# Performance work log

Measured on AMD Instinct MI355X. Metric: run time of the kernel, lower is better.

The kernel has to match this reference:

```python
"""Two layers of a hybrid decoder trunk with parallel gated token mixers.

Input  x: (BATCH, SEQ, D_MODEL) float32 residual stream.
Output  : (BATCH, SEQ, D_MODEL) residual stream after DEPTH layers (meta tokens dropped).

Per layer:
  h = RMSNorm(x)
  one combined input projection h @ w_in -> columns split into
    [MLA c_q latent | MLA c_kv latent | MLA shared rotary key |
     stick-breaking q,k,v | differential q(2 maps),k(2 maps),v | 3 gate logits]
  branch A: multi-head latent attention (low-rank q/kv, decoupled rotary key, QK-norm)
  branch B: stick-breaking attention (no softmax, no positions, strictly causal)
  branch C: differential attention (two softmax maps, learned lambda, rotary, QK-norm)
  each branch -> D_MODEL via its row block of w_branch, merged by per-channel sigmoid
  gates (one per branch), then one output projection w_out; residual add.
  then RMSNorm -> squared-ReLU MLP (4*D_MODEL) -> residual add.
Sixteen learned meta tokens are prepended (positions 0..15). The sequence is left-padded
with BLOCK - N_META masked slots so the meta tokens fill query block 0 alone and the real
tokens start on a block boundary; padded slots are never visible as keys.
"""
import math
import jax, jax.numpy as jnp
from jax import lax

D_MODEL = 1024
BATCH = 4
SEQ = 4096
DEPTH = 2

N_META = 16
BLOCK = 128
PAD = BLOCK - N_META
ROPE_THETA = 10000.0
NORM_EPS = 1e-6
MASK_VALUE = -1e30

MLA_HEADS = 8
MLA_Q_LORA = 256
MLA_KV_LORA = 128
MLA_NOPE = 64
MLA_ROPE = 32
MLA_V = 64
MLA_QK = MLA_NOPE + MLA_ROPE
SB_HEADS = 8
SB_HEAD_DIM = 64
DIFF_HEADS = 4
DIFF_HEAD_DIM = 64
DIFF_V_DIM = 2 * DIFF_HEAD_DIM
N_BRANCHES = 3
MLA_OUT = MLA_HEADS * MLA_V
SB_OUT = SB_HEADS * SB_HEAD_DIM
DIFF_QK = DIFF_HEADS * 2 * DIFF_HEAD_DIM
DIFF_OUT = DIFF_HEADS * DIFF_V_DIM
BRANCH_WIDTH = MLA_OUT + SB_OUT + DIFF_OUT
D_FF = 4 * D_MODEL
IN_SIZES = (MLA_Q_LORA, MLA_KV_LORA, MLA_ROPE,
            SB_OUT, SB_OUT, SB_OUT,
            DIFF_QK, DIFF_QK, DIFF_OUT,
            N_BRANCHES * D_MODEL)
IN_COLS = sum(IN_SIZES)


def _split_cols(t, sizes):
    outs, off = [], 0
    for s in sizes:
        outs.append(t[..., off:off + s])
        off += s
    return outs


def _rmsnorm(x, g):
    x32 = x.astype(jnp.float32)
    y = x32 * lax.rsqrt(jnp.mean(x32 * x32, axis=-1, keepdims=True) + NORM_EPS)
    return (y * g.astype(jnp.float32)).astype(x.dtype)


def _rope(x, pos):
    d = x.shape[-1]
    half = d // 2
    inv_freq = jnp.exp(-math.log(ROPE_THETA) * (2.0 * jnp.arange(half, dtype=jnp.float32) / d))
    ang = pos.astype(jnp.float32)[:, None] * inv_freq[None, :]
    cos = jnp.cos(ang).astype(x.dtype)
    sin = jnp.sin(ang).astype(x.dtype)
    x1, x2 = x[..., :half], x[..., half:]
    return jnp.concatenate([x1 * cos - x2 * sin, x1 * sin + x2 * cos], axis=-1)


def _heads(t, n_heads):
    b, p, _ = t.shape
    return t.reshape(b, p, n_heads, -1).transpose(0, 2, 1, 3)


def _to_blocks(t):
    b, h, p, d = t.shape
    return t.reshape(b, h, p // BLOCK, BLOCK, d).transpose(2, 0, 1, 3, 4)


def _from_blocks(o):
    nb, b, h, blk, d = o.shape
    return o.transpose(1, 0, 3, 2, 4).reshape(b, nb * blk, h * d)


def _scores(qb, k, scale):
    return jnp.einsum('bhqd,bhkd->bhqk', qb, k).astype(jnp.float32) * scale


def _masked_softmax(s, mask):
    return jax.nn.softmax(jnp.where(mask[None, None], s, MASK_VALUE), axis=-1)


def _softmax_attention(q, k, v, scale):
    p_len = q.shape[2]
    kidx = jnp.arange(p_len)
    kvalid = kidx >= PAD

    def block(args):
        qb, qi = args
        mask = (kidx[None, :] <= qi[:, None]) & kvalid[None, :]
        p = _masked_softmax(_scores(qb, k, scale), mask)
        return jnp.einsum('bhqk,bhkd->bhqd', p.astype(v.dtype), v)

    return _from_blocks(lax.map(block, (_to_blocks(q), kidx.reshape(-1, BLOCK))))


def _stick_breaking_attention(q, k, v):
    p_len = q.shape[2]
    scale = q.shape[-1] ** -0.5
    kidx = jnp.arange(p_len)
    kvalid = kidx >= PAD

    def block(args):
        qb, qi = args
        z = _scores(qb, k, scale)
        mask = ((kidx[None, :] < qi[:, None]) & kvalid[None, :])[None, None]
        log_keep = jnp.where(mask, jax.nn.log_sigmoid(-z), 0.0)
        suffix = lax.cumsum(log_keep, axis=3, reverse=True) - log_keep
        a = jnp.where(mask, jnp.exp(jax.nn.log_sigmoid(z) + suffix), 0.0)
        return jnp.einsum('bhqk,bhkd->bhqd', a.astype(v.dtype), v)

    return _from_blocks(lax.map(block, (_to_blocks(q), kidx.reshape(-1, BLOCK))))


def _differential_attention(q1, q2, k1, k2, v, lam):
    p_len = q1.shape[2]
    scale = q1.shape[-1] ** -0.5
    kidx = jnp.arange(p_len)
    kvalid = kidx >= PAD

    def block(args):
        q1b, q2b, qi = args
        mask = (kidx[None, :] <= qi[:, None]) & kvalid[None, :]
        p1 = _masked_softmax(_scores(q1b, k1, scale), mask)
        p2 = _masked_softmax(_scores(q2b, k2, scale), mask)
        w = p1 - lam * p2
        return jnp.einsum('bhqk,bhkd->bhqd', w.astype(v.dtype), v)

    return _from_blocks(lax.map(block, (_to_blocks(q1), _to_blocks(q2), kidx.reshape(-1, BLOCK))))


def setup_inputs(seed: int = 0) -> dict:
    key = jax.random.key(seed)
    ks = jax.random.split(key, 24)
    f32 = jnp.float32

    def nrm(k, shape, scale):
        return jax.random.normal(k, shape, f32) * scale

    def gain(k, shape):
        return 1.0 + 0.02 * jax.random.normal(k, shape, f32)

    return {
        "x": jax.random.normal(ks[0], (BATCH, SEQ, D_MODEL), f32),
        "meta_tokens": nrm(ks[1], (N_META, D_MODEL), 1.0),
        "ln1_g": gain(ks[2], (DEPTH, D_MODEL)),
        "w_in": nrm(ks[3], (DEPTH, D_MODEL, IN_COLS), D_MODEL ** -0.5),
        "mla_cq_norm_g": gain(ks[4], (DEPTH, MLA_Q_LORA)),
        "mla_ckv_norm_g": gain(ks[5], (DEPTH, MLA_KV_LORA)),
        "mla_w_uq": nrm(ks[6], (DEPTH, MLA_Q_LORA, MLA_HEADS * MLA_QK), MLA_Q_LORA ** -0.5),
        "mla_w_ukv": nrm(ks[7], (DEPTH, MLA_KV_LORA, MLA_HEADS * (MLA_NOPE + MLA_V)), MLA_KV_LORA ** -0.5),
        "mla_q_norm_g": gain(ks[8], (DEPTH, MLA_QK)),
        "mla_k_norm_g": gain(ks[9], (DEPTH, MLA_QK)),
        "diff_q_norm_g": gain(ks[10], (DEPTH, DIFF_HEAD_DIM)),
        "diff_k_norm_g": gain(ks[11], (DEPTH, DIFF_HEAD_DIM)),
        "diff_lambda": nrm(ks[12], (DEPTH, 4, DIFF_HEAD_DIM), 0.1),
        "diff_out_norm_g": gain(ks[13], (DEPTH, DIFF_V_DIM)),
        "gate_b": nrm(ks[14], (DEPTH, N_BRANCHES * D_MODEL), 0.02),
        "w_branch": nrm(ks[15], (DEPTH, BRANCH_WIDTH, D_MODEL), MLA_OUT ** -0.5),
        "w_out": nrm(ks[16], (DEPTH, D_MODEL, D_MODEL), D_MODEL ** -0.5),
        "ln2_g": gain(ks[17], (DEPTH, D_MODEL)),
        "w_ff1": nrm(ks[18], (DEPTH, D_MODEL, D_FF), D_MODEL ** -0.5),
        "w_ff2": nrm(ks[19], (DEPTH, D_FF, D_MODEL), D_FF ** -0.5),
    }


def reference(x, meta_tokens, ln1_g, w_in, mla_cq_norm_g, mla_ckv_norm_g, mla_w_uq, mla_w_ukv,
              mla_q_norm_g, mla_k_norm_g, diff_q_norm_g, diff_k_norm_g, diff_lambda,
              diff_out_norm_g, gate_b, w_branch, w_out, ln2_g, w_ff1, w_ff2):
    b, seq, d = x.shape
    pad = jnp.zeros((b, PAD, d), x.dtype)
    meta = jnp.broadcast_to(meta_tokens.astype(x.dtype)[None], (b, N_META, d))
    h_res = jnp.concatenate([pad, meta, x], axis=1)
    p_len = h_res.shape[1]
    pos = jnp.maximum(jnp.arange(p_len) - PAD, 0)

    for layer in range(DEPTH):
        h = _rmsnorm(h_res, ln1_g[layer])
        proj = h @ w_in[layer]
        (c_q, c_kv, k_rope, sb_q, sb_k, sb_v,
         df_q, df_k, df_v, gate_logits) = _split_cols(proj, IN_SIZES)

        q = _heads(_rmsnorm(c_q, mla_cq_norm_g[layer]) @ mla_w_uq[layer], MLA_HEADS)
        kv = _heads(_rmsnorm(c_kv, mla_ckv_norm_g[layer]) @ mla_w_ukv[layer], MLA_HEADS)
        k_nope, v_mla = kv[..., :MLA_NOPE], kv[..., MLA_NOPE:]
        k_r = jnp.broadcast_to(k_rope[:, None], (b, MLA_HEADS, p_len, MLA_ROPE))
        k = jnp.concatenate([k_nope, k_r], axis=-1)
        q = _rmsnorm(q, mla_q_norm_g[layer])
        k = _rmsnorm(k, mla_k_norm_g[layer])
        q = jnp.concatenate([q[..., :MLA_NOPE], _rope(q[..., MLA_NOPE:], pos)], axis=-1)
        k = jnp.concatenate([k[..., :MLA_NOPE], _rope(k[..., MLA_NOPE:], pos)], axis=-1)
        out_a = _softmax_attention(q, k, v_mla, MLA_QK ** -0.5)

        out_b = _stick_breaking_attention(_heads(sb_q, SB_HEADS), _heads(sb_k, SB_HEADS),
                                          _heads(sb_v, SB_HEADS))

        dq = _heads(df_q, DIFF_HEADS)
        dk = _heads(df_k, DIFF_HEADS)
        dv = _heads(df_v, DIFF_HEADS)
        qn, kn = diff_q_norm_g[layer], diff_k_norm_g[layer]
        q1 = _rope(_rmsnorm(dq[..., :DIFF_HEAD_DIM], qn), pos)
        q2 = _rope(_rmsnorm(dq[..., DIFF_HEAD_DIM:], qn), pos)
        k1 = _rope(_rmsnorm(dk[..., :DIFF_HEAD_DIM], kn), pos)
        k2 = _rope(_rmsnorm(dk[..., DIFF_HEAD_DIM:], kn), pos)
        lam_init = 0.8 - 0.6 * math.exp(-0.3 * layer)
        lp = diff_lambda[layer].astype(jnp.float32)
        lam = jnp.exp(jnp.sum(lp[0] * lp[1])) - jnp.exp(jnp.sum(lp[2] * lp[3])) + lam_init
        o_c = _differential_attention(q1, q2, k1, k2, dv, lam)
        o_c = _rmsnorm(o_c.reshape(b, p_len, DIFF_HEADS, DIFF_V_DIM), diff_out_norm_g[layer])
        out_c = (o_c * (1.0 - lam_init)).reshape(b, p_len, DIFF_OUT)

        gates = jax.nn.sigmoid(gate_logits + gate_b[layer]).reshape(b, p_len, N_BRANCHES, d)
        wb_a, wb_b, wb_c = _split_cols(w_branch[layer].T, (MLA_OUT, SB_OUT, DIFF_OUT))
        merged = (gates[:, :, 0] * (out_a @ wb_a.T)
                  + gates[:, :, 1] * (out_b @ wb_b.T)
                  + gates[:, :, 2] * (out_c @ wb_c.T))
        h_res = h_res + merged @ w_out[layer]

        h2 = _rmsnorm(h_res, ln2_g[layer])
        h_res = h_res + jnp.square(jax.nn.relu(h2 @ w_ff1[layer])) @ w_ff2[layer]

    return h_res[:, PAD + N_META:]
```

## Files before the change

kernel.hip:

```cpp
#include <hip/hip_runtime.h>
#include <hip/hip_cooperative_groups.h>
#include <stdint.h>
#include <stdio.h>
namespace cg = cooperative_groups;

typedef unsigned short bf16_t;
typedef short bf16x8 __attribute__((ext_vector_type(8)));
typedef short s16x4 __attribute__((ext_vector_type(4)));
typedef float f32x16 __attribute__((ext_vector_type(16)));
typedef unsigned u32x2 __attribute__((ext_vector_type(2)));
typedef unsigned u32x4 __attribute__((ext_vector_type(4)));
typedef float f32x4 __attribute__((ext_vector_type(4)));
#define DEVI __device__ __forceinline__
#define LAS __attribute__((address_space(3)))
typedef LAS const char* lds_cptr;
typedef __attribute__((address_space(1))) unsigned short gbf16_t;
typedef __attribute__((address_space(1))) float gf32_t;
typedef short v4i16_t __attribute__((ext_vector_type(4)));

constexpr int DM = 1024, NB_ = 4, SEQ = 4096, PLEN = 4224, MROWS = NB_ * PLEN, NQT = 33, PADN = 112, NMETA = 16;
constexpr int IN_COLS = 6560, NMAIN = 3488, PROJ_LD = 3584;
constexpr int C_CQ = 0, C_CKV = 256, C_KR = 384, C_SBQ = 416, C_SBK = 928, C_SBV = 1440, C_DQ = 1952, C_DK = 2464, C_DV = 2976;
constexpr float EPS = 1e-6f, LOG2E = 1.4426950408889634f;
constexpr int NTHREADS = 256;
// ... 191 lines not shown
            v.x *= s; v.y *= s; v.z *= s; v.w *= s;
        }
        float* d = tile + kk * 65 + nn;
        d[0] = v.x; d[1] = v.y; d[2] = v.z; d[3] = v.w;
    }
    __syncthreads();
    {
        const int n = t >> 2, kq = t & 3;
        unsigned pk[8];
#pragma unroll
        for (int j = 0; j < 8; ++j) pk[j] = cvt_pk(tile[(16 * kq + 2 * j) * 65 + n], tile[(16 * kq + 2 * j + 1) * 65 + n]);
        bf16_t* dst = Wt + (size_t)(tn * 64 + n) * Kdst + tk * 64 + 16 * kq;
        *(uint4*)dst = make_uint4(pk[0], pk[1], pk[2], pk[3]);
        *(uint4*)(dst + 8) = make_uint4(pk[4], pk[5], pk[6], pk[7]);
    }
    __syncthreads();
}

DEVI void phase_prep(const Params& p, int layer, char* lds) {
    bf16_t* Wb = (bf16_t*)(p.ws + OFF_W);
    float* tile = (float*)lds;
    const float lam_init = 0.8f - 0.6f * expf(-0.3f * (float)layer);
    struct Job { const float* W; const float* ks; bf16_t* Wt; int ldw, n0, N, Kdst, nt; float kc; };
    Job* jobs = (Job*)(lds + 32768);
    __syncthreads();
    if (p.tid < 10) {
        const int j = p.tid;
        Job jb; jb.n0 = 0; jb.ks = nullptr; jb.kc = 1.f; jb.ldw = 1024; jb.N = 1024; jb.Kdst = 1024;
        if (j == 0) { jb.W = p.w_in + (size_t)layer * DM * IN_COLS; jb.ldw = IN_COLS; jb.N = NMAIN; jb.Wt = Wb + W_IN; jb.ks = p.ln1_g + layer * DM; jb.nt = 56 * 16; }
        else if (j == 1) { jb.W = p.w_in + (size_t)layer * DM * IN_COLS; jb.ldw = IN_COLS; jb.n0 = NMAIN; jb.N = 3072; jb.Wt = Wb + W_GATE; jb.ks = p.ln1_g + layer * DM; jb.nt = 48 * 16; }
        else if (j == 2) { jb.W = p.w_uq + (size_t)layer * 256 * 768; jb.ldw = 768; jb.N = 768; jb.Kdst = 256; jb.Wt = Wb + W_UQ; jb.ks = p.cq_g + layer * 256; jb.nt = 12 * 4; }
        else if (j == 3) { jb.W = p.w_ukv + (size_t)layer * 128 * 1024; jb.Kdst = 128; jb.Wt = Wb + W_UKV; jb.ks = p.ckv_g + layer * 128; jb.nt = 16 * 2; }
        else if (j == 4) { jb.W = p.w_br + (size_t)layer * 1536 * 1024; jb.Kdst = 768; jb.Wt = Wb + W_BA; jb.nt = 16 * 12; }
        else if (j == 5) { jb.W = p.w_br + (size_t)layer * 1536 * 1024 + (size_t)512 * 1024; jb.Kdst = 512; jb.Wt = Wb + W_BB; jb.nt = 16 * 8; }
        else if (j == 6) { jb.W = p.w_br + (size_t)layer * 1536 * 1024 + (size_t)1024 * 1024; jb.Kdst = 512; jb.Wt = Wb + W_BC; jb.ks = p.dout_g + layer * 128; jb.kc = 1.f - lam_init; jb.nt = 16 * 8; }
        else if (j == 7) { jb.W = p.w_out + (size_t)layer * DM * DM; jb.Wt = Wb + W_OUT; jb.nt = 16 * 16; }
        else if (j == 8) { jb.W = p.w_ff1 + (size_t)layer * DM * 4096; jb.ldw = 4096; jb.N = 4096; jb.Wt = Wb + W_FF1; jb.ks = p.ln2_g + layer * DM; jb.nt = 64 * 16; }
        else { jb.W = p.w_ff2 + (size_t)layer * 4096 * DM; jb.Kdst = 4096; jb.Wt = Wb + W_FF2; jb.nt = 16 * 64; }
        jobs[j] = jb;
    }
    __syncthreads();
    int cum = 0;
#pragma unroll 1
    for (int j = 0; j < 10; ++j) {
        const Job jb = jobs[j];
        const int nkt = jb.Kdst / 64, G = (int)gridDim.x;
        const int t0 = ((int)blockIdx.x + G - (cum % G)) % G;
        for (int tt = t0; tt < jb.nt; tt += G) convert_tile(p.tid, jb.W, jb.ldw, jb.n0, jb.N, jb.Wt, jb.Kdst, tt / nkt, tt % nkt, j, jb.ks, jb.kc, tile);
        cum += jb.nt;
    }
    if (blockIdx.x == 0 && p.tid < 64) {
        const int l = p.tid;
        float a = fmaxf(fabsf(p.mq_g[layer * 96 + l]), l < 32 ? fabsf(p.mq_g[layer * 96 + 64 + l]) : 0.f);
        float b = fmaxf(fabsf(p.mk_g[layer * 96 + l]), l < 32 ? fabsf(p.mk_g[layer * 96 + 64 + l]) : 0.f);
        float c = fabsf(p.dq_g[layer * 64 + l]), d = fabsf(p.dk_g[layer * 64 + l]);
        const float* lp = p.dlam + layer * 256;
        float s1 = lp[l] * lp[64 + l], s2 = lp[128 + l] * lp[192 + l];
#pragma unroll
        for (int o = 32; o >= 1; o >>= 1) {
            a = fmaxf(a, __shfl_xor(a, o)); b = fmaxf(b, __shfl_xor(b, o)); c = fmaxf(c, __shfl_xor(c, o)); d = fmaxf(d, __shfl_xor(d, o));
            s1 += __shfl_xor(s1, o); s2 += __shfl_xor(s2, o);
        }
        if (l == 0) {
            float* cs = (float*)(p.ws + OFF_CONST) + layer * 16;
            cs[0] = sqrtf(96.f) * a * b * LOG2E;
            cs[1] = 8.f * c * d * LOG2E;
            cs[2] = expf(s1) - expf(s2) + lam_init;
        }
    }
    if (layer == 0) {
        bf16_t* hb = (bf16_t*)(p.ws + OFF_HB);
        float* part = (float*)(p.ws + OFF_PART);
        const int lane = p.tid & 63, wv = blockIdx.x * 4 + (p.tid >> 6), nwv = gridDim.x * 4;
        for (int m = wv; m < MROWS; m += nwv) {
            f32x4 v[4];
            const int mi = (m - NREAL) & 127;
            const float* src = m < NREAL ? p.x + (size_t)m * DM : (mi >= PADN ? p.meta + (size_t)(mi - PADN) * DM : nullptr);
#pragma unroll
            for (int i = 0; i < 4; ++i) v[i] = src ? *(const f32x4*)(src + lane * 16 + i * 4) : (f32x4){0.f, 0.f, 0.f, 0.f};
            float* dst = rowptr(p, m);
            float s = 0.f;
#pragma unroll
            for (int i = 0; i < 4; ++i) {
                if (dst) *(f32x4*)(dst + lane * 16 + i * 4) = v[i];
                s += v[i].x * v[i].x + v[i].y * v[i].y + v[i].z * v[i].z + v[i].w * v[i].w;
            }
            u32x4 h0 = (u32x4){cvt_pk(v[0].x, v[0].y), cvt_pk(v[0].z, v[0].w), cvt_pk(v[1].x, v[1].y), cvt_pk(v[1].z, v[1].w)};
            u32x4 h1 = (u32x4){cvt_pk(v[2].x, v[2].y), cvt_pk(v[2].z, v[2].w), cvt_pk(v[3].x, v[3].y), cvt_pk(v[3].z, v[3].w)};
            *(u32x4*)(hb + (size_t)m * DM + lane * 16) = h0;
            *(u32x4*)(hb + (size_t)m * DM + lane * 16 + 8) = h1;
            s += __shfl_xor(s, 1); s += __shfl_xor(s, 2);
            if ((lane & 3) == 0) part[(size_t)m * 16 + (lane >> 2)] = s;
        }
    }
}


typedef float f32x4v __attribute__((ext_vector_type(4)));
DEVI int meta_row0(int b) { return NREAL + b * 128 + PADN; }
DEVI void mini_gemm(const int TID, const bf16_t* __restrict__ A, int lda, const bf16_t* __restrict__ Wt, int ldb, int K, float (&v)[4], char* lds) {
    const int lane = TID & 63, w = TID >> 6, r16 = lane & 15, kg = lane >> 4, kq = K >> 2;
    f32x4v acc[4];
#pragma unroll
    for (int cb = 0; cb < 4; ++cb) acc[cb] = (f32x4v){0.f, 0.f, 0.f, 0.f};
    const bf16_t* ap = A + (size_t)r16 * lda + w * kq + kg * 8;
    const bf16_t* bp = Wt + (size_t)r16 * ldb + w * kq + kg * 8;
#pragma unroll 4
    for (int k = 0; k < kq; k += 32) {
        typedef __attribute__((address_space(1))) const bf16x8 gfrag_t;
        const bf16x8 a = *(gfrag_t*)(ap + k);
#pragma unroll
        for (int cb = 0; cb < 4; ++cb) {
            const bf16x8 bb = *(gfrag_t*)(bp + (size_t)(cb * 16) * ldb + k);
            acc[cb] = __builtin_amdgcn_mfma_f32_16x16x32_bf16(a, bb, acc[cb], 0, 0, 0);
        }
    }
    float* red = (float*)lds;
    __syncthreads();
#pragma unroll
    for (int cb = 0; cb < 4; ++cb)
#pragma unroll
        for (int j = 0; j < 4; ++j) red[((w * 4 + cb) * 4 + j) * 64 + lane] = acc[cb][j];
    __syncthreads();
#pragma unroll
    for (int j = 0; j < 4; ++j) v[j] = (red[((0 * 4 + w) * 4 + j) * 64 + lane] + red[((1 * 4 + w) * 4 + j) * 64 + lane]) + (red[((2 * 4 + w) * 4 + j) * 64 + lane] + red[((3 * 4 + w) * 4 + j) * 64 + lane]);
}
DEVI void mini_rinv(const int TID, float* rinv, const float* part, int stride, int n, float div, int m0) {
    __syncthreads();
    if (TID < 16) { float s = 0.f; for (int j = 0; j < n; ++j) s += part[(size_t)(m0 + TID) * stride + j]; rinv[TID] = rsqrtf(s / div + EPS); }
    __syncthreads();
}
DEVI void mini_rowsum(const int TID, float (&sq)[4], char* lds) {
    const int lane = TID & 63, w = TID >> 6;
#pragma unroll
    for (int j = 0; j < 4; ++j) { float x = sq[j]; x += __shfl_xor(x, 1); x += __shfl_xor(x, 2); x += __shfl_xor(x, 4); x += __shfl_xor(x, 8); sq[j] = x; }
    float* red = (float*)lds + 4096;
    __syncthreads();
    if ((lane & 15) == 0) {
#pragma unroll
        for (int j = 0; j < 4; ++j) red[w * 16 + (lane >> 4) * 4 + j] = sq[j];
    }
    __syncthreads();
#pragma unroll
    for (int j = 0; j < 4; ++j) { const int r = (lane >> 4) * 4 + j; sq[j] = (red[r] + red[16 + r]) + (red[32 + r] + red[48 + r]); }
}


DEVI void store_pair_bf16(gbf16_t* base, unsigned o, unsigned pitch, float a, float b, bool odd) {
    const float x = odd ? a : b;
    const float y = __int_as_float(__builtin_amdgcn_mov_dpp(__float_as_int(x), 0xB1, 0xf, 0xf, true));
    const unsigned pk = odd ? cvt_pk(y, b) : cvt_pk(a, y);
    *(__attribute__((address_space(1))) unsigned*)(base + (odd ? o + pitch - 1 : o)) = pk;
}
DEVI void phase_inproj(const Params& p, char* lds, float* rinv) {
    const bf16_t* hb = (const bf16_t*)(p.ws + OFF_HB);
    const bf16_t* Wt = (const bf16_t*)(p.ws + OFF_W) + W_IN;
    bf16_t* proj = (bf16_t*)(p.ws + OFF_PROJ);
    const float* part = (const float*)(p.ws + OFF_PART);
    float* pcq = (float*)(p.ws + OFF_PCQ); float* pckv = (float*)(p.ws + OFF_PCKV);
    const int lane = p.tid & 63, w = p.tid >> 6, wm = w >> 1, wn = w & 1, hi = lane >> 5, l32 = lane & 31;
    const int ntiles = MT_REAL * 28;
    for (int t = blockIdx.x; t < ntiles; t += gridDim.x) {
        const int mt = t % MT_REAL, nt = t / MT_REAL, m0 = mt * 128, n0 = nt * 128;
        compute_rinv(p.tid, rinv, part, 16, 16, 1024.f, m0);
        f32x16 acc[2][2]; zero_acc<2>(acc);
        gemm_acc<2>(p.tid, hb + (size_t)m0 * DM, DM, Wt + (size_t)n0 * DM, DM, DM, acc, lds);
        const unsigned po = (unsigned)(m0 + wm * 64 + 4 * hi) * PROJ_LD + (unsigned)(n0 + wn * 64 + l32);
#pragma unroll
        for (int mb = 0; mb < 2; ++mb)
#pragma unroll
            for (int rh = 0; rh < 2; ++rh) {
                float sq[8];
#pragma unroll
                for (int k = 0; k < 8; ++k) {
                    const int r = 8 * rh + k;
                    const float ri = rinv[wm * 64 + mb * 32 + crow(r, hi)];
                    const unsigned o = po + (unsigned)(mb * 32 + (r & 3) + 8 * (r >> 2)) * PROJ_LD;
                    const float v0 = acc[mb][0][r] * ri, v1 = acc[mb][1][r] * ri;
                    ((gbf16_t*)proj)[o] = (bf16_t)(cvt_pk(v0, 0.f) & 0xffffu); ((gbf16_t*)proj)[o + 32] = (bf16_t)(cvt_pk(v1, 0.f) & 0xffffu);
                    sq[k] = v0 * v0 + v1 * v1;
                }
                if (nt <= 2) {
#pragma unroll
                    for (int o = 16; o >= 1; o >>= 1) {
                        float tq[8];
#pragma unroll
                        for (int k = 0; k < 8; ++k) tq[k] = __shfl_xor(sq[k], o);
#pragma unroll
                        for (int k = 0; k < 8; ++k) sq[k] += tq[k];
                    }
                    if (l32 == 0) {
#pragma unroll
                        for (int k = 0; k < 8; ++k) { const int m = m0 + wm * 64 + mb * 32 + crow(8 * rh + k, hi); if (nt < 2) pcq[(size_t)m * 4 + nt * 2 + wn] = sq[k]; else pckv[(size_t)m * 2 + wn] = sq[k]; }
                    }
                }
                __builtin_amdgcn_sched_barrier(0);
            }
    }
    for (int pc = blockIdx.x; pc < 4 * 56; pc += gridDim.x) {
        const int b = pc & 3, g = pc >> 2, m0 = meta_row0(b);
        mini_rinv(p.tid, rinv, part, 16, 16, 1024.f, m0);
        float v[4], sq[4];
        mini_gemm(p.tid, hb + (size_t)m0 * DM, DM, Wt + (size_t)g * 64 * DM, DM, DM, v, lds);
        const int n = g * 64 + w * 16 + (lane & 15);
#pragma unroll
        for (int j = 0; j < 4; ++j) {
            const int rr = (lane >> 4) * 4 + j;
            const float val = v[j] * rinv[rr];
            sq[j] = val * val;
            proj[(size_t)(m0 + rr) * PROJ_LD + n] = (bf16_t)(cvt_pk(val, 0.f) & 0xffffu);
        }
        if (g < 6) {
            mini_rowsum(p.tid, sq, lds);
            if (w == 0 && (lane & 15) == 0) {
#pragma unroll
                for (int j = 0; j < 4; ++j) { const int m = m0 + (lane >> 4) * 4 + j; if (g < 4) pcq[(size_t)m * 4 + g] = sq[j]; else pckv[(size_t)m * 2 + g - 4] = sq[j]; }
            }
        }
    }
}

DEVI void phase_upproj(const Params& p, char* lds, float* rinv) {
    const bf16_t* proj = (const bf16_t*)(p.ws + OFF_PROJ);
    const bf16_t* Wb = (const bf16_t*)(p.ws + OFF_W);
    bf16_t* mq = (bf16_t*)(p.ws + OFF_MQ); bf16_t* mk = (bf16_t*)(p.ws + OFF_MK); bf16_t* mv = (bf16_t*)(p.ws + OFF_MV);
    const float* pcq = (const float*)(p.ws + OFF_PCQ); const float* pckv = (const float*)(p.ws + OFF_PCKV);
    const int lane = p.tid & 63, w = p.tid >> 6, wm = w >> 1, wn = w & 1, hi = lane >> 5, l32 = lane & 31;
    const int ntiles = MT_REAL * 14;
    for (int t = blockIdx.x; t < ntiles; t += gridDim.x) {
        const int mt = t % MT_REAL, nt = t / MT_REAL, m0 = mt * 128;
        f32x16 acc[2][2]; zero_acc<2>(acc);
        if (nt < 6) {
            compute_rinv(p.tid, rinv, pcq, 4, 4, 256.f, m0);
            gemm_acc<2>(p.tid, proj + (size_t)m0 * PROJ_LD + C_CQ, PROJ_LD, Wb + W_UQ + (size_t)nt * 128 * 256, 256, 256, acc, lds);
        } else {
            compute_rinv(p.tid, rinv, pckv, 2, 2, 128.f, m0);
// ... 286 lines not shown
            u32x4* stash = (u32x4*)(lds + 49152) + tid;
#pragma unroll
            for (int db = 0; db < 1; ++db)
#pragma unroll
                for (int r = 0; r < 8; ++r) o1p[db][r] = cvt_pk(O[db][2 * r] * i1, O[db][2 * r + 1] * i1);
#pragma unroll
            for (int db = 1; db < 4; ++db)
#pragma unroll
                for (int c = 0; c < 2; ++c) {
                    u32x4 uu = {cvt_pk(O[db][8 * c] * i1, O[db][8 * c + 1] * i1), cvt_pk(O[db][8 * c + 2] * i1, O[db][8 * c + 3] * i1),
                                cvt_pk(O[db][8 * c + 4] * i1, O[db][8 * c + 5] * i1), cvt_pk(O[db][8 * c + 6] * i1, O[db][8 * c + 7] * i1)};
                    stash[((db - 1) * 2 + c) * 256] = uu;
                }
            attn_pass<64, 128, 0>(tl, Q1 + 64, PROJ_LD, K1 + 64, PROJ_LD, V, PROJ_LD, b, qt, Mb_diff, O, l2, lds, flags);
            l2 += __shfl_xor(l2, 32);
            const float i2 = l2 > 0.f ? lam / l2 : 0.f;
            float ss = 0.f;
#pragma unroll
            for (int db = 0; db < 1; ++db)
#pragma unroll
                for (int r = 0; r < 8; ++r) {
                    const float a = bf2f(o1p[db][r] & 0xffffu) - O[db][2 * r] * i2, c = bf2f(o1p[db][r] >> 16) - O[db][2 * r + 1] * i2;
                    O[db][2 * r] = a; O[db][2 * r + 1] = c; ss += a * a + c * c;
                }
#pragma unroll
            for (int db = 1; db < 4; ++db)
#pragma unroll
                for (int c = 0; c < 2; ++c) {
                    const u32x4 uu = stash[((db - 1) * 2 + c) * 256];
#pragma unroll
                    for (int e = 0; e < 4; ++e) {
                        const int r = 8 * c + 2 * e;
                        const float a = bf2f(uu[e] & 0xffffu) - O[db][r] * i2, cc = bf2f(uu[e] >> 16) - O[db][r + 1] * i2;
                        O[db][r] = a; O[db][r + 1] = cc; ss += a * a + cc * cc;
                    }
                }
            ss += __shfl_xor(ss, 32);
            const float ri = rsqrtf(ss * (1.f / 128.f) + EPS);
            if (!p.pad2) store_o<4>(Q1, PROJ_LD, qrow, hi, O, ri);
        } else if (v >= 16 && v < 48 && (ATT_ONLY < 0 || ATT_ONLY == 1)) {
            int tl = p.tid; asm volatile("" : "+v"(tl));
            const int vv = v - 16, b = vv >> 3, h = vv & 7;
            const int qrow = (qt == 0 ? NREAL + b * 128 : b * SEQ + 128 * (qt - 1)) + 32 * w + l32;
            bf16_t* Q = mq + h * 96;
            const bf16_t* K = mk + h * 96;
            const bf16_t* V = mv + h * 64;
            f32x16 O[2]; float l;
            attn_pass<96, 64, 0>(tl, Q, 768, K, 768, V, 512, b, qt, Mb_mla, O, l, lds, flags);
            l += __shfl_xor(l, 32);
            if (!p.pad2) store_o<2>(Q, 768, qrow, hi, O, l > 0.f ? 1.f / l : 0.f);
        } else if (v >= 48 && (ATT_ONLY < 0 || ATT_ONLY == 2)) {
            int tl = p.tid; asm volatile("" : "+v"(tl));
            const int vv = v - 48, b = vv >> 3, h = vv & 7;
            const int qrow = (qt == 0 ? NREAL + b * 128 : b * SEQ + 128 * (qt - 1)) + 32 * w + l32;
            bf16_t* base = proj;
            f32x16 O[2]; float l;
            attn_pass<64, 64, 1>(tl, base + C_SBQ + h * 64, PROJ_LD, base + C_SBK + h * 64, PROJ_LD, base + C_SBV + h * 64, PROJ_LD, b, qt, 0.f, O, l, lds, flags);
            if (!p.pad2) store_o<2>(base + C_SBQ + h * 64, PROJ_LD, qrow, hi, O, 1.f);
        }
    }
}

DEVI bf16_t* gate_ptr(const Params& p, int br, int m) {
    if (br == 0) return (bf16_t*)(p.ws + OFF_MERGED) + (size_t)m * DM;
    return (bf16_t*)(p.ws + OFF_PROJ) + (size_t)m * PROJ_LD + (br == 1 ? C_SBK : C_DK);
}
DEVI void phase_gates(const Params& p, int layer, char* lds, float* rinv) {
    const bf16_t* hb = (const bf16_t*)(p.ws + OFF_HB);
    const bf16_t* Wt = (const bf16_t*)(p.ws + OFF_W) + W_GATE;
    const float* part = (const float*)(p.ws + OFF_PART);
    const float* gb = p.gate_b + layer * 3072;
    const int lane = p.tid & 63, w = p.tid >> 6, wm = w >> 1, wn = w & 1, hi = lane >> 5, l32 = lane & 31;
    const int ntiles = MT_REAL * 12;
    for (int t = blockIdx.x; t < ntiles; t += gridDim.x) {
        const int mt = t % MT_REAL, nt = t / MT_REAL, m0 = mt * 128, n0 = nt * 256, br = nt >> 2;
        compute_rinv(p.tid, rinv, part, 16, 16, 1024.f, m0);
        f32x16 acc[2][4]; zero_acc<4>(acc);
        gemm_acc<4, 64, 1>(p.tid, hb + (size_t)m0 * DM, DM, Wt + (size_t)n0 * DM, DM, DM, acc, lds);
        float bias[4];
#pragma unroll
        for (int nb = 0; nb < 4; ++nb) bias[nb] = gb[n0 + wn * 128 + nb * 32 + l32];
        bf16_t* gbase = gate_ptr(p, br, 0); const unsigned gpitch = br == 0 ? DM : PROJ_LD;
        const unsigned go = (unsigned)(m0 + wm * 64 + 4 * hi) * gpitch + (unsigned)((n0 & 1023) + wn * 128 + l32);
        const bool odd = lane & 1;
#pragma unroll
        for (int mb = 0; mb < 2; ++mb)
#pragma unroll
            for (int r = 0; r < 16; r += 2) {
                const int rl = wm * 64 + mb * 32 + crow(r, hi);
                const float ri0 = rinv[rl], ri1 = rinv[rl + 1];
                const unsigned o = go + (unsigned)(mb * 32 + (r & 3) + 8 * (r >> 2)) * gpitch;
#pragma unroll
                for (int nb = 0; nb < 4; ++nb) {
                    const float z0 = acc[mb][nb][r] * ri0 + bias[nb], z1 = acc[mb][nb][r + 1] * ri1 + bias[nb];
                    store_pair_bf16((gbf16_t*)gbase, o + nb * 32, gpitch, 1.f / (1.f + __builtin_amdgcn_exp2f(-z0 * LOG2E)), 1.f / (1.f + __builtin_amdgcn_exp2f(-z1 * LOG2E)), odd);
                }
                if ((r & 3) == 2) __builtin_amdgcn_sched_barrier(0);
            }
    }
    for (int pc = blockIdx.x; pc < 4 * 48; pc += gridDim.x) {
        const int b = pc & 3, g = pc >> 2, m0 = meta_row0(b), br = g >> 4;
        mini_rinv(p.tid, rinv, part, 16, 16, 1024.f, m0);
        float v[4];
        mini_gemm(p.tid, hb + (size_t)m0 * DM, DM, Wt + (size_t)g * 64 * DM, DM, DM, v, lds);
        const int n = g * 64 + w * 16 + (lane & 15);
        const float bias = gb[n];
#pragma unroll
        for (int j = 0; j < 4; ++j) {
            const int rr = (lane >> 4) * 4 + j;
            const float z = v[j] * rinv[rr] + bias;
            gate_ptr(p, br, m0 + rr)[n & 1023] = (bf16_t)(cvt_pk(1.f / (1.f + __builtin_amdgcn_exp2f(-z * LOG2E)), 0.f) & 0xffffu);
        }
    }
}

DEVI void phase_merge(const Params& p, int layer, char* lds, float* rinv) {
    const bf16_t* Wb = (const bf16_t*)(p.ws + OFF_W);
    const bf16_t* proj = (const bf16_t*)(p.ws + OFF_PROJ);
    const bf16_t* mq = (const bf16_t*)(p.ws + OFF_MQ);
    bf16_t* merged = (bf16_t*)(p.ws + OFF_MERGED);
    const int lane = p.tid & 63, w = p.tid >> 6, wm = w >> 1, wn = w & 1, hi = lane >> 5, l32 = lane & 31;
    const int ntiles = MT_REAL * 8;
    for (int t = blockIdx.x; t < ntiles; t += gridDim.x) {
        const int mt = t % MT_REAL, nt = t / MT_REAL, m0 = mt * 128, n0 = nt * 128;
        f32x16 mg[2][2]; zero_acc<2>(mg);
#pragma unroll 1
        for (int br = 0; br < 3; ++br) {
            const bf16_t* A; int lda, K; const bf16_t* W;
            if (br == 0) { A = mq + (size_t)m0 * 768; lda = 768; K = 768; W = Wb + W_BA + (size_t)n0 * 768; }
            else if (br == 1) { A = proj + (size_t)m0 * PROJ_LD + C_SBQ; lda = PROJ_LD; K = 512; W = Wb + W_BB + (size_t)n0 * 512; }
            else { A = proj + (size_t)m0 * PROJ_LD + C_DQ; lda = PROJ_LD; K = 512; W = Wb + W_BC + (size_t)n0 * 512; }
            f32x16 acc[2][2]; zero_acc<2>(acc);
            gemm_acc<2>(p.tid, A, lda, W, K, K, acc, lds);
            const bf16_t* gbase = gate_ptr(p, br, 0); const unsigned gpitch = br == 0 ? DM : PROJ_LD;
            const unsigned go = (unsigned)(m0 + wm * 64 + 4 * hi) * gpitch + (unsigned)(n0 + wn * 64 + l32);
#pragma unroll
            for (int mb = 0; mb < 2; ++mb)
#pragma unroll
                for (int r = 0; r < 16; ++r) {
                    const unsigned o = go + (unsigned)(mb * 32 + (r & 3) + 8 * (r >> 2)) * gpitch;
#pragma unroll
                    for (int nb = 0; nb < 2; ++nb) mg[mb][nb][r] += bf2f(((const gbf16_t*)gbase)[o + nb * 32]) * acc[mb][nb][r];
                    if ((r & 7) == 7) __builtin_amdgcn_sched_barrier(0);
                }
        }
#pragma unroll
        for (int mb = 0; mb < 2; ++mb)
#pragma unroll
            for (int r = 0; r < 16; ++r) {
                const int m = m0 + wm * 64 + mb * 32 + crow(r, hi);
#pragma unroll
                for (int nb = 0; nb < 2; ++nb) merged[(size_t)m * DM + n0 + wn * 64 + nb * 32 + l32] = (bf16_t)(cvt_pk(mg[mb][nb][r], 0.f) & 0xffffu);
            }
    }
    for (int pc = blockIdx.x; pc < 4 * 16; pc += gridDim.x) {
        const int b = pc & 3, gq = pc >> 2, m0 = meta_row0(b), n0 = gq * 64;
        const int n = n0 + w * 16 + (lane & 15);
        float mg[4] = {0.f, 0.f, 0.f, 0.f};
#pragma unroll 1
        for (int br = 0; br < 3; ++br) {
            const bf16_t* A; int lda, K; const bf16_t* W;
            if (br == 0) { A = mq + (size_t)m0 * 768; lda = 768; K = 768; W = Wb + W_BA + (size_t)n0 * 768; }
            else if (br == 1) { A = proj + (size_t)m0 * PROJ_LD + C_SBQ; lda = PROJ_LD; K = 512; W = Wb + W_BB + (size_t)n0 * 512; }
            else { A = proj + (size_t)m0 * PROJ_LD + C_DQ; lda = PROJ_LD; K = 512; W = Wb + W_BC + (size_t)n0 * 512; }
            float v[4];
            mini_gemm(p.tid, A, lda, W, K, K, v, lds);
#pragma unroll
            for (int j = 0; j < 4; ++j) mg[j] += bf2f(gate_ptr(p, br, m0 + (lane >> 4) * 4 + j)[n]) * v[j];
        }
#pragma unroll
        for (int j = 0; j < 4; ++j) merged[(size_t)(m0 + (lane >> 4) * 4 + j) * DM + n] = (bf16_t)(cvt_pk(mg[j], 0.f) & 0xffffu);
    }
}

DEVI void phase_resid(const Params& p, const bf16_t* A, int K, const bf16_t* Wt, char* lds) {
    bf16_t* hb = (bf16_t*)(p.ws + OFF_HB);
    float* part = (float*)(p.ws + OFF_PART);
    const int lane = p.tid & 63, w = p.tid >> 6, wm = w >> 1, wn = w & 1, hi = lane >> 5, l32 = lane & 31;
    const int ntiles = MT_REAL * 4;
    for (int t = blockIdx.x; t < ntiles; t += gridDim.x) {
        const int mt = t % MT_REAL, nt = t / MT_REAL, m0 = mt * 128, n0 = nt * 256;
        f32x16 acc[2][4]; zero_acc<4>(acc);
        gemm_acc<4, 64, 1>(p.tid, A + (size_t)m0 * K, K, Wt + (size_t)n0 * K, K, K, acc, lds);
        gf32_t* outg = (gf32_t*)p.out; gbf16_t* hbg = (gbf16_t*)hb;
        const unsigned ho = (unsigned)(m0 + wm * 64 + 4 * hi) * DM + (unsigned)(n0 + wn * 128 + l32);
#pragma unroll
        for (int mb = 0; mb < 2; ++mb)
#pragma unroll
            for (int rg = 0; rg < 4; ++rg) {
                float hv[4][4];
#pragma unroll
                for (int j = 0; j < 4; ++j)
#pragma unroll
                    for (int nb = 0; nb < 4; ++nb) hv[j][nb] = outg[ho + (unsigned)(mb * 32 + 8 * rg + j) * DM + nb * 32];
                __builtin_amdgcn_sched_barrier(0);
                float sq[8];
#pragma unroll
                for (int j = 0; j < 4; ++j)
#pragma unroll
                    for (int nb = 0; nb < 4; ++nb) {
                        const float h = hv[j][nb] + acc[mb][nb][4 * rg + j];
                        const unsigned o = ho + (unsigned)(mb * 32 + 8 * rg + j) * DM + nb * 32;
                        if (!p.pad2) { outg[o] = h; hbg[o] = (bf16_t)(cvt_pk(h, 0.f) & 0xffffu); }
                        if ((nb & 1) == 0) sq[2 * j + (nb >> 1)] = h * h; else sq[2 * j + (nb >> 1)] += h * h;
                    }
#pragma unroll
                for (int o = 16; o >= 1; o >>= 1) {
                    float tq[8];
#pragma unroll
                    for (int k = 0; k < 8; ++k) tq[k] = __shfl_xor(sq[k], o);
#pragma unroll
                    for (int k = 0; k < 8; ++k) sq[k] += tq[k];
                }
                if (l32 == 0 && !p.pad2) {
#pragma unroll
                    for (int j = 0; j < 4; ++j) {
                        float* pp = part + (size_t)(m0 + wm * 64 + mb * 32 + 8 * rg + 4 * hi + j) * 16 + nt * 4 + wn * 2;
                        pp[0] = sq[2 * j]; pp[1] = sq[2 * j + 1];
                    }
                }
                __builtin_amdgcn_sched_barrier(0);
            }
    }
    for (int pc = blockIdx.x; pc < 4 * 16; pc += gridDim.x) {
        const int b = pc & 3, g = pc >> 2, m0 = meta_row0(b);
        float v[4], sq[4];
        mini_gemm(p.tid, A + (size_t)m0 * K, K, Wt + (size_t)g * 64 * K, K, K, v, lds);
        const int n = g * 64 + w * 16 + (lane & 15);
#pragma unroll
        for (int j = 0; j < 4; ++j) {
            const int m = m0 + (lane >> 4) * 4 + j;
            float* hp = rowptr(p, m);
            const float h = hp[n] + v[j];
            if (!p.pad2) { hp[n] = h; hb[(size_t)m * DM + n] = (bf16_t)(cvt_pk(h, 0.f) & 0xffffu); }
            sq[j] = h * h;
        }
        mini_rowsum(p.tid, sq, lds);
        if (w == 0 && (lane & 15) == 0 && !p.pad2) {
#pragma unroll
            for (int j = 0; j < 4; ++j) part[(size_t)(m0 + (lane >> 4) * 4 + j) * 16 + g] = sq[j];
        }
    }
}

DEVI void phase_ff1(const Params& p, char* lds, float* rinv) {
    const bf16_t* hb = (const bf16_t*)(p.ws + OFF_HB);
    const bf16_t* Wt = (const bf16_t*)(p.ws + OFF_W) + W_FF1;
    bf16_t* ff = (bf16_t*)(p.ws + OFF_FF);
    const float* part = (const float*)(p.ws + OFF_PART);
    const int lane = p.tid & 63, w = p.tid >> 6, wm = w >> 1, wn = w & 1, hi = lane >> 5, l32 = lane & 31;
    const int ntiles = MT_REAL * 16;
    for (int t = blockIdx.x; t < ntiles; t += gridDim.x) {
        const int mt = t % MT_REAL, nt = t / MT_REAL, m0 = mt * 128, n0 = nt * 256;
        compute_rinv(p.tid, rinv, part, 16, 16, 1024.f, m0);
        f32x16 acc[2][4]; zero_acc<4>(acc);
        gemm_acc<4, 64, 1>(p.tid, hb + (size_t)m0 * DM, DM, Wt + (size_t)n0 * DM, DM, DM, acc, lds);
        const unsigned fo = (unsigned)(m0 + wm * 64 + 4 * hi) * 4096u + (unsigned)(n0 + wn * 128 + l32);
        const bool odd = lane & 1;
#pragma unroll
        for (int mb = 0; mb < 2; ++mb)
#pragma unroll
            for (int r = 0; r < 16; r += 2) {
                const int rl = wm * 64 + mb * 32 + crow(r, hi);
                const float ri0 = rinv[rl], ri1 = rinv[rl + 1];
                const unsigned o = fo + (unsigned)(mb * 32 + (r & 3) + 8 * (r >> 2)) * 4096u;
#pragma unroll
                for (int nb = 0; nb < 4; ++nb) {
                    const float v0 = fmaxf(acc[mb][nb][r] * ri0, 0.f), v1 = fmaxf(acc[mb][nb][r + 1] * ri1, 0.f);
                    store_pair_bf16((gbf16_t*)ff, o + nb * 32, 4096u, v0 * v0, v1 * v1, odd);
                }
                if ((r & 3) == 2) __builtin_amdgcn_sched_barrier(0);
            }
    }
    for (int pc = blockIdx.x; pc < 4 * 64; pc += gridDim.x) {
        const int b = pc & 3, g = pc >> 2, m0 = meta_row0(b);
        mini_rinv(p.tid, rinv, part, 16, 16, 1024.f, m0);
        float v[4];
        mini_gemm(p.tid, hb + (size_t)m0 * DM, DM, Wt + (size_t)g * 64 * DM, DM, DM, v, lds);
        const int n = g * 64 + w * 16 + (lane & 15);
#pragma unroll
        for (int j = 0; j < 4; ++j) {
            const int rr = (lane >> 4) * 4 + j;
            const float x = fmaxf(v[j] * rinv[rr], 0.f);
            ff[(size_t)(m0 + rr) * 4096 + n] = (bf16_t)(cvt_pk(x * x, 0.f) & 0xffffu);
        }
    }
}

__global__ void __launch_bounds__(NTHREADS, 2) hybrid_fwd(Params p) {
    __shared__ __attribute__((aligned(16))) char smem[73728];
    __shared__ __attribute__((aligned(16))) float rinv[128];
    __shared__ __attribute__((aligned(16))) int sh[16];
    __shared__ uint4 xb_words;
    if (p.never) cg::this_grid().sync();
    if (threadIdx.x == 0) xb_words = make_uint4(0u, 0u, 0u, 0u);
    __syncthreads();
    XcdBarrier xb;
    if (p.use_bar) xb = xcd_barrier_post((unsigned*)(p.ws + OFF_BAR), (volatile LAS unsigned*)&xb_words);
    for (int ph = p.ph_lo; ph < p.ph_hi; ++ph) {
#ifndef PROBE_REP
#define PROBE_REP -1
#endif
#ifndef ONLYP
#define ONLYP -1
#endif
        constexpr int PER = PROBE_REP >= 0 ? 11 : 10;
        const int layer = ph / PER, si = ph % PER;
        const int s = (PROBE_REP >= 0 && si > PROBE_REP) ? si - 1 : si;
        Params q = p;
        q.tid = threadIdx.x;
        q.pad2 = (PROBE_REP >= 0 && si == PROBE_REP && (s == 4 || s == 7 || s == 9)) ? 1 : 0;
        asm volatile("" : "+s"(q.ws), "+s"(q.out), "+v"(q.tid) :: "memory");
        const bf16_t* Wb = (const bf16_t*)(q.ws + OFF_W);
        switch (s) {
            case 0: if (ONLYP < 0 || ONLYP == 0) phase_prep(q, layer, smem); break;
            case 1: if (ONLYP < 0 || ONLYP == 1) phase_inproj(q, smem, rinv); break;
            case 2: if (ONLYP < 0 || ONLYP == 2) phase_upproj(q, smem, rinv); break;
            case 3: if (ONLYP < 0 || ONLYP == 3) phase_normrope(q, layer, smem); break;
            case 4: if (ONLYP < 0 || ONLYP == 4) phase_attn(q, layer, smem, sh); break;
            case 5: if (ONLYP < 0 || ONLYP == 5) phase_gates(q, layer, smem, rinv); break;
            case 6: if (ONLYP < 0 || ONLYP == 6) phase_merge(q, layer, smem, rinv); break;
            case 7: if (ONLYP < 0 || ONLYP == 7) phase_resid(q, (const bf16_t*)(q.ws + OFF_MERGED), 1024, Wb + W_OUT, smem); break;
            case 8: if (ONLYP < 0 || ONLYP == 8) phase_ff1(q, smem, rinv); break;
            default: if (ONLYP < 0 || ONLYP == 9) phase_resid(q, (const bf16_t*)(q.ws + OFF_FF), 4096, Wb + W_FF2, smem); break;
        }
        if (ph + 1 < p.ph_hi && p.use_bar) xcd_barrier(xb);
    }
}

#ifndef ONE_LAUNCH
#define ONE_LAUNCH 1
#endif

extern "C" void kernel_launch(void* const* d_in, const int* in_sizes, int n_in, void* d_out, int out_size, void* d_ws, size_t ws_size, hipStream_t stream) {
    if (ws_size < WS_NEED) { fprintf(stderr, "workspace too small: %zu < %zu\n", ws_size, (size_t)WS_NEED); return; }
    Params p{};
    const float** f = (const float**)&p;
    for (int i = 0; i < 20; ++i) f[i] = (const float*)d_in[i];
    p.out = (float*)d_out; p.ws = (char*)d_ws; p.never = 0;
    hipMemsetAsync(d_ws, 0, ZERO_BYTES, stream);
    const int grid = 512;
#if ONE_LAUNCH
    p.ph_lo = 0; p.ph_hi = (PROBE_REP >= 0) ? 22 : 20; p.use_bar = 1;
    void* args[] = {&p};
    hipError_t e = hipLaunchCooperativeKernel((void*)hybrid_fwd, dim3(grid), dim3(NTHREADS), args, 0, stream);
    if (e != hipSuccess) fprintf(stderr, "cooperative launch failed: %s\n", hipGetErrorString(e));
#else
    for (int ph = 0; ph < 20; ++ph) {
        p.ph_lo = ph; p.ph_hi = ph + 1; p.use_bar = 0;
        hybrid_fwd<<<grid, NTHREADS, 0, stream>>>(p);
    }
#endif
}
```

Before: 2.830 ms.

## Skip residual copy of input rows and use plain bf16 stores in epilogues

In layer 0, the prep phase no longer copies real input rows into the output buffer. The first residual GEMM now reads the residual directly from the input x, and later residual phases read from out. Separately, the gate and FF1 epilogues drop the DPP-paired 32-bit bf16 store helper and write one 16-bit element per thread per row. This removes a full fp32 read/write pass over the residual, at the cost of more, narrower global stores in two epilogues.

```diff
diff --git a/kernel.hip b/kernel.hip
--- a/kernel.hip
+++ b/kernel.hip
@@ -297,7 +297,7 @@
             float s = 0.f;
 #pragma unroll
             for (int i = 0; i < 4; ++i) {
-                if (dst) *(f32x4*)(dst + lane * 16 + i * 4) = v[i];
+                if (dst && m >= NREAL) *(f32x4*)(dst + lane * 16 + i * 4) = v[i];
                 s += v[i].x * v[i].x + v[i].y * v[i].y + v[i].z * v[i].z + v[i].w * v[i].w;
             }
             u32x4 h0 = (u32x4){cvt_pk(v[0].x, v[0].y), cvt_pk(v[0].z, v[0].w), cvt_pk(v[1].x, v[1].y), cvt_pk(v[1].z, v[1].w)};
@@ -360,13 +360,6 @@
     for (int j = 0; j < 4; ++j) { const int r = (lane >> 4) * 4 + j; sq[j] = (red[r] + red[16 + r]) + (red[32 + r] + red[48 + r]); }
 }
 
-
-DEVI void store_pair_bf16(gbf16_t* base, unsigned o, unsigned pitch, float a, float b, bool odd) {
-    const float x = odd ? a : b;
-    const float y = __int_as_float(__builtin_amdgcn_mov_dpp(__float_as_int(x), 0xB1, 0xf, 0xf, true));
-    const unsigned pk = odd ? cvt_pk(y, b) : cvt_pk(a, y);
-    *(__attribute__((address_space(1))) unsigned*)(base + (odd ? o + pitch - 1 : o)) = pk;
-}
 DEVI void phase_inproj(const Params& p, char* lds, float* rinv) {
     const bf16_t* hb = (const bf16_t*)(p.ws + OFF_HB);
     const bf16_t* Wt = (const bf16_t*)(p.ws + OFF_W) + W_IN;
@@ -819,20 +812,19 @@
         for (int nb = 0; nb < 4; ++nb) bias[nb] = gb[n0 + wn * 128 + nb * 32 + l32];
         bf16_t* gbase = gate_ptr(p, br, 0); const unsigned gpitch = br == 0 ? DM : PROJ_LD;
         const unsigned go = (unsigned)(m0 + wm * 64 + 4 * hi) * gpitch + (unsigned)((n0 & 1023) + wn * 128 + l32);
-        const bool odd = lane & 1;
 #pragma unroll
         for (int mb = 0; mb < 2; ++mb)
 #pragma unroll
-            for (int r = 0; r < 16; r += 2) {
+            for (int r = 0; r < 16; ++r) {
                 const int rl = wm * 64 + mb * 32 + crow(r, hi);
-                const float ri0 = rinv[rl], ri1 = rinv[rl + 1];
+                const float ri = rinv[rl];
                 const unsigned o = go + (unsigned)(mb * 32 + (r & 3) + 8 * (r >> 2)) * gpitch;
 #pragma unroll
                 for (int nb = 0; nb < 4; ++nb) {
-                    const float z0 = acc[mb][nb][r] * ri0 + bias[nb], z1 = acc[mb][nb][r + 1] * ri1 + bias[nb];
-                    store_pair_bf16((gbf16_t*)gbase, o + nb * 32, gpitch, 1.f / (1.f + __builtin_amdgcn_exp2f(-z0 * LOG2E)), 1.f / (1.f + __builtin_amdgcn_exp2f(-z1 * LOG2E)), odd);
-                }
-                if ((r & 3) == 2) __builtin_amdgcn_sched_barrier(0);
+                    const float z = acc[mb][nb][r] * ri + bias[nb];
+                    ((gbf16_t*)gbase)[o + nb * 32] = (bf16_t)(cvt_pk(1.f / (1.f + __builtin_amdgcn_exp2f(-z * LOG2E)), 0.f) & 0xffffu);
+                }
+                if ((r & 3) == 3) __builtin_amdgcn_sched_barrier(0);
             }
     }
     for (int pc = blockIdx.x; pc < 4 * 48; pc += gridDim.x) {
@@ -910,7 +902,7 @@
     }
 }
 
-DEVI void phase_resid(const Params& p, const bf16_t* A, int K, const bf16_t* Wt, char* lds) {
+DEVI void phase_resid(const Params& p, const bf16_t* A, int K, const bf16_t* Wt, char* lds, const float* rsrc) {
     bf16_t* hb = (bf16_t*)(p.ws + OFF_HB);
     float* part = (float*)(p.ws + OFF_PART);
     const int lane = p.tid & 63, w = p.tid >> 6, wm = w >> 1, wn = w & 1, hi = lane >> 5, l32 = lane & 31;
@@ -919,7 +911,7 @@
         const int mt = t % MT_REAL, nt = t / MT_REAL, m0 = mt * 128, n0 = nt * 256;
         f32x16 acc[2][4]; zero_acc<4>(acc);
         gemm_acc<4, 64, 1>(p.tid, A + (size_t)m0 * K, K, Wt + (size_t)n0 * K, K, K, acc, lds);
-        gf32_t* outg = (gf32_t*)p.out; gbf16_t* hbg = (gbf16_t*)hb;
+        gf32_t* outg = (gf32_t*)p.out; gbf16_t* hbg = (gbf16_t*)hb; const gf32_t* srcg = (const gf32_t*)rsrc;
         const unsigned ho = (unsigned)(m0 + wm * 64 + 4 * hi) * DM + (unsigned)(n0 + wn * 128 + l32);
 #pragma unroll
         for (int mb = 0; mb < 2; ++mb)
@@ -929,7 +921,7 @@
 #pragma unroll
                 for (int j = 0; j < 4; ++j)
 #pragma unroll
-                    for (int nb = 0; nb < 4; ++nb) hv[j][nb] = outg[ho + (unsigned)(mb * 32 + 8 * rg + j) * DM + nb * 32];
+                    for (int nb = 0; nb < 4; ++nb) hv[j][nb] = srcg[ho + (unsigned)(mb * 32 + 8 * rg + j) * DM + nb * 32];
                 __builtin_amdgcn_sched_barrier(0);
                 float sq[8];
 #pragma unroll
@@ -993,20 +985,18 @@
         f32x16 acc[2][4]; zero_acc<4>(acc);
         gemm_acc<4, 64, 1>(p.tid, hb + (size_t)m0 * DM, DM, Wt + (size_t)n0 * DM, DM, DM, acc, lds);
         const unsigned fo = (unsigned)(m0 + wm * 64 + 4 * hi) * 4096u + (unsigned)(n0 + wn * 128 + l32);
-        const bool odd = lane & 1;
 #pragma unroll
         for (int mb = 0; mb < 2; ++mb)
 #pragma unroll
-            for (int r = 0; r < 16; r += 2) {
-                const int rl = wm * 64 + mb * 32 + crow(r, hi);
-                const float ri0 = rinv[rl], ri1 = rinv[rl + 1];
+            for (int r = 0; r < 16; ++r) {
+                const float ri = rinv[wm * 64 + mb * 32 + crow(r, hi)];
                 const unsigned o = fo + (unsigned)(mb * 32 + (r & 3) + 8 * (r >> 2)) * 4096u;
 #pragma unroll
                 for (int nb = 0; nb < 4; ++nb) {
-                    const float v0 = fmaxf(acc[mb][nb][r] * ri0, 0.f), v1 = fmaxf(acc[mb][nb][r + 1] * ri1, 0.f);
-                    store_pair_bf16((gbf16_t*)ff, o + nb * 32, 4096u, v0 * v0, v1 * v1, odd);
-                }
-                if ((r & 3) == 2) __builtin_amdgcn_sched_barrier(0);
+                    const float v = fmaxf(acc[mb][nb][r] * ri, 0.f);
+                    ((gbf16_t*)ff)[o + nb * 32] = (bf16_t)(cvt_pk(v * v, 0.f) & 0xffffu);
+                }
+                if ((r & 3) == 3) __builtin_amdgcn_sched_barrier(0);
             }
     }
     for (int pc = blockIdx.x; pc < 4 * 64; pc += gridDim.x) {
@@ -1057,9 +1047,9 @@
             case 4: if (ONLYP < 0 || ONLYP == 4) phase_attn(q, layer, smem, sh); break;
             case 5: if (ONLYP < 0 || ONLYP == 5) phase_gates(q, layer, smem, rinv); break;
             case 6: if (ONLYP < 0 || ONLYP == 6) phase_merge(q, layer, smem, rinv); break;
-            case 7: if (ONLYP < 0 || ONLYP == 7) phase_resid(q, (const bf16_t*)(q.ws + OFF_MERGED), 1024, Wb + W_OUT, smem); break;
+            case 7: if (ONLYP < 0 || ONLYP == 7) phase_resid(q, (const bf16_t*)(q.ws + OFF_MERGED), 1024, Wb + W_OUT, smem, layer == 0 ? q.x : q.out); break;
             case 8: if (ONLYP < 0 || ONLYP == 8) phase_ff1(q, smem, rinv); break;
-            default: if (ONLYP < 0 || ONLYP == 9) phase_resid(q, (const bf16_t*)(q.ws + OFF_FF), 4096, Wb + W_FF2, smem); break;
+            default: if (ONLYP < 0 || ONLYP == 9) phase_resid(q, (const bf16_t*)(q.ws + OFF_FF), 4096, Wb + W_FF2, smem, q.out); break;
         }
         if (ph + 1 < p.ph_hi && p.use_bar) xcd_barrier(xb);
     }
```

New measurement: 2.792 ms (median of 2 runs). About the same (-1.4%).
